# Optimization experiments

Hardware: AMD Instinct MI355X
Metric: run time of the kernel (lower is better)

Reference implementation:

```python
"""Hybrid decoder trunk: DEPTH pre-RMSNorm residual layers, each with
  (1) a parallel token-mixing block: one combined input projection feeds
      a differential-attention branch (T5 relative bias) and a forgetting-attention
      branch (FoX cumulative log-forget bias). Each branch is projected to D_MODEL,
      the two are merged by per-channel sigmoid gates computed from the same
      normalised input, then one output projection.
  (2) a PEER product-key expert-retrieval channel mixer (16384 single-neuron experts).
A final RMSNorm is applied at the end.
Input x: (BATCH, SEQ, D_MODEL) float32. Output: (BATCH, SEQ, D_MODEL).
"""
import math
import jax, jax.numpy as jnp
from jax import lax
import numpy as np

D_MODEL = 1024
BATCH = 8
SEQ = 2048
DEPTH = 2

HEAD_DIM = 64
N_DIFF_HEADS = 4
DIFF_V_DIM = 2 * HEAD_DIM
DIFF_QK = N_DIFF_HEADS * 2 * HEAD_DIM
DIFF_WIDTH = N_DIFF_HEADS * DIFF_V_DIM
N_FOX_HEADS = 8
FOX_WIDTH = N_FOX_HEADS * HEAD_DIM
N_BUCKETS = 32
MAX_DISTANCE = 128
Q_BLOCK = 128
N_KEYS = 128
N_EXPERTS = N_KEYS * N_KEYS
PEER_HEADS = 8
PEER_TOPK = 16
PEER_QDIM = 256
PEER_HALF = PEER_QDIM // 2
TOKEN_BLOCK = 128
EPS = 1e-6
IN_SIZES = (DIFF_QK, DIFF_QK, DIFF_WIDTH, FOX_WIDTH, FOX_WIDTH, FOX_WIDTH, N_FOX_HEADS, D_MODEL, D_MODEL)
IN_WIDTH = sum(IN_SIZES)


def rms_norm(x, g):
    xf = x.astype(jnp.float32)
    y = xf * lax.rsqrt(jnp.mean(xf * xf, axis=-1, keepdims=True) + EPS)
    return (y * g.astype(jnp.float32)).astype(x.dtype)


def t5_bucket(dist):
    n = jnp.maximum(dist, 0)
    max_exact = N_BUCKETS // 2
    nf = jnp.maximum(n, 1).astype(jnp.float32)
    large = max_exact + (jnp.log(nf / max_exact) / math.log(MAX_DISTANCE / max_exact)
                         * (N_BUCKETS - max_exact)).astype(jnp.int32)
    large = jnp.minimum(large, N_BUCKETS - 1)
    return jnp.where(n < max_exact, n, large)


def diff_attention(q, k, v, rel_bias, lam, lam_init, subln_g):
    B, S = q.shape[0], q.shape[1]
    scale = HEAD_DIM ** -0.5
    lf = lam.astype(jnp.float32)
    lam_full = jnp.exp(jnp.sum(lf[0] * lf[1])) - jnp.exp(jnp.sum(lf[2] * lf[3])) + lam_init
    outs = []
    for blk in range(S // Q_BLOCK):
        q0 = blk * Q_BLOCK
        end = q0 + Q_BLOCK
        logits = jnp.einsum('bqhmd,bkhmd->bhmqk', q[:, q0:end], k[:, :end]).astype(jnp.float32) * scale
        dist = (q0 + jnp.arange(Q_BLOCK))[:, None] - jnp.arange(end)[None, :]
        bias = jnp.transpose(rel_bias[t5_bucket(dist)], (2, 0, 1))[:, None]
        logits = jnp.where(dist >= 0, logits + bias.astype(jnp.float32), -jnp.inf)
        probs = jax.nn.softmax(logits, axis=-1)
        weights = probs[:, :, 0] - lam_full * probs[:, :, 1]
        outs.append(jnp.einsum('bhqk,bkhd->bqhd', weights.astype(v.dtype), v[:, :end]))
    o = jnp.concatenate(outs, axis=1)
    o = rms_norm(o, subln_g) * (1.0 - lam_init)
    return o.reshape(B, S, DIFF_WIDTH)


def forgetting_attention(q, k, v, f_logit):
    B, S = q.shape[0], q.shape[1]
    scale = HEAD_DIM ** -0.5
    c = jnp.swapaxes(jnp.cumsum(jax.nn.log_sigmoid(f_logit.astype(jnp.float32)), axis=1), 1, 2)
    outs = []
    for blk in range(S // Q_BLOCK):
        q0 = blk * Q_BLOCK
        end = q0 + Q_BLOCK
        logits = jnp.einsum('bqhd,bkhd->bhqk', q[:, q0:end], k[:, :end]).astype(jnp.float32) * scale
        decay = c[:, :, q0:end, None] - c[:, :, None, :end]
        dist = (q0 + jnp.arange(Q_BLOCK))[:, None] - jnp.arange(end)[None, :]
        logits = jnp.where(dist >= 0, logits + decay, -jnp.inf)
        probs = jax.nn.softmax(logits, axis=-1)
        outs.append(jnp.einsum('bhqk,bkhd->bqhd', probs.astype(v.dtype), v[:, :end]))
    return jnp.concatenate(outs, axis=1).reshape(B, S, FOX_WIDTH)


def peer_ffn(h, w_query, sub_keys, expert_u, expert_v):
    B, S, D = h.shape
    T = B * S
    t = h.reshape(T, D)
    q = (t @ w_query).reshape(T, PEER_HEADS, 2, PEER_HALF)
    s = jnp.einsum('thpd,pnd->thpn', q, sub_keys).astype(jnp.float32)
    top_s, top_i = lax.top_k(s, PEER_TOPK)
    cand_s = (top_s[:, :, 0, :, None] + top_s[:, :, 1, None, :]).reshape(T, PEER_HEADS, PEER_TOPK * PEER_TOPK)
    cand_i = (top_i[:, :, 0, :, None] * N_KEYS + top_i[:, :, 1, None, :]).reshape(T, PEER_HEADS, PEER_TOPK * PEER_TOPK)
    best_s, best_pos = lax.top_k(cand_s, PEER_TOPK)
    experts = jnp.take_along_axis(cand_i, best_pos, axis=-1).reshape(T, PEER_HEADS * PEER_TOPK)
    gates = jax.nn.softmax(best_s, axis=-1).reshape(T, PEER_HEADS * PEER_TOPK)
    nblk = T // TOKEN_BLOCK

    def expert_block(args):
        tb, eb, gb = args
        act = jax.nn.gelu(jnp.einsum('td,ted->te', tb, expert_u[eb]).astype(jnp.float32), approximate=False)
        return jnp.einsum('te,ted->td', (gb * act).astype(tb.dtype), expert_v[eb])

    out = lax.map(expert_block, (t.reshape(nblk, TOKEN_BLOCK, D),
                                 experts.reshape(nblk, TOKEN_BLOCK, -1),
                                 gates.reshape(nblk, TOKEN_BLOCK, -1)))
    return out.reshape(B, S, D)


def setup_inputs(seed: int = 0) -> dict:
    key = jax.random.key(seed)
    ks = jax.random.split(key, 17)
    nrm = lambda k, shape, scale: jax.random.normal(k, shape, jnp.float32) * scale
    return {
        "x": nrm(ks[0], (BATCH, SEQ, D_MODEL), 1.0),
        "norm1_g": 1.0 + nrm(ks[1], (DEPTH, D_MODEL), 0.02),
        "w_in": nrm(ks[2], (DEPTH, D_MODEL, IN_WIDTH), D_MODEL ** -0.5),
        "b_forget": 2.0 + nrm(ks[3], (DEPTH, N_FOX_HEADS), 0.1),
        "diff_lambda": nrm(ks[4], (DEPTH, 4, HEAD_DIM), 0.1),
        "diff_subln_g": 1.0 + nrm(ks[5], (DEPTH, DIFF_V_DIM), 0.02),
        "w_diff_o": nrm(ks[6], (DEPTH, DIFF_WIDTH, D_MODEL), DIFF_WIDTH ** -0.5),
        "w_fox_o": nrm(ks[7], (DEPTH, FOX_WIDTH, D_MODEL), FOX_WIDTH ** -0.5),
        "w_out": nrm(ks[8], (DEPTH, D_MODEL, D_MODEL), D_MODEL ** -0.5),
        "norm2_g": 1.0 + nrm(ks[9], (DEPTH, D_MODEL), 0.02),
        "w_query": nrm(ks[10], (DEPTH, D_MODEL, PEER_HEADS * PEER_QDIM), D_MODEL ** -0.5),
        "sub_keys": nrm(ks[11], (DEPTH, 2, N_KEYS, PEER_HALF), PEER_HALF ** -0.5),
        "expert_u": nrm(ks[12], (DEPTH, N_EXPERTS, D_MODEL), D_MODEL ** -0.5),
        "expert_v": nrm(ks[13], (DEPTH, N_EXPERTS, D_MODEL), (PEER_HEADS * PEER_TOPK) ** -0.5),
        "rel_bias": nrm(ks[14], (N_BUCKETS, N_DIFF_HEADS), 0.5),
        "final_norm_g": 1.0 + nrm(ks[15], (D_MODEL,), 0.02),
    }


def reference(x, norm1_g, w_in, b_forget, diff_lambda, diff_subln_g, w_diff_o, w_fox_o, w_out,
              norm2_g, w_query, sub_keys, expert_u, expert_v, rel_bias, final_norm_g):
    B, S, D = x.shape
    split_points = np.cumsum(IN_SIZES)[:-1].tolist()
    for layer in range(DEPTH):
        lam_init = 0.8 - 0.6 * math.exp(-0.3 * layer)
        h = rms_norm(x, norm1_g[layer])
        proj = h @ w_in[layer]
        dq, dk, dv, fq, fk, fv, ff, ga, gb = jnp.split(proj, split_points, axis=-1)
        y_diff = diff_attention(dq.reshape(B, S, N_DIFF_HEADS, 2, HEAD_DIM),
                                dk.reshape(B, S, N_DIFF_HEADS, 2, HEAD_DIM),
                                dv.reshape(B, S, N_DIFF_HEADS, DIFF_V_DIM),
                                rel_bias, diff_lambda[layer], lam_init, diff_subln_g[layer])
        y_fox = forgetting_attention(fq.reshape(B, S, N_FOX_HEADS, HEAD_DIM),
                                     fk.reshape(B, S, N_FOX_HEADS, HEAD_DIM),
                                     fv.reshape(B, S, N_FOX_HEADS, HEAD_DIM),
                                     ff + b_forget[layer])
        merged = jax.nn.sigmoid(ga) * (y_diff @ w_diff_o[layer]) + jax.nn.sigmoid(gb) * (y_fox @ w_fox_o[layer])
        x = x + merged @ w_out[layer]
        x = x + peer_ffn(rms_norm(x, norm2_g[layer]), w_query[layer], sub_keys[layer],
                         expert_u[layer], expert_v[layer])
    return rms_norm(x, final_norm_g)
```

## Files before the change

kernel.hip:

```cpp
#include <hip/hip_runtime.h>
#include <hip/hip_cooperative_groups.h>
#include <cstdio>
#include <cstdint>
#include <math.h>
namespace cg = cooperative_groups;
namespace pg8 {
#define PG8_LAS __attribute__((address_space(3)))
typedef unsigned short bf16_t;
typedef short bf16x8 __attribute__((ext_vector_type(8)));
typedef float f32x4 __attribute__((ext_vector_type(4)));
typedef unsigned u32x4 __attribute__((ext_vector_type(4)));
constexpr int BM = 256, BK = 64, HALF = 128, HTB = HALF * BK * 2  , STAGE_BYTES = 8 * HTB, NXCD = 8, WGM = 8;

__host__ __device__ __forceinline__ int lds_byte(int r, int c) { const int st = (r >> 4) * 2 + (c >> 5), rr = r & 15, cc = c & 31, ob = rr * 64 + cc * 2; return st * 1024 + (ob ^ (((ob >> 9) & 1) << 5)); }
__host__ __device__ __forceinline__ void stage_rc(int b, int& R, int& C) { const int st = b / 1024, sb = b % 1024, swz = sb ^ (((sb >> 9) & 1) << 5); R = (st >> 1) * 16 + swz / 64; C = (st & 1) * 32 + (swz % 64) / 2; }
__host__ __device__ __forceinline__ int perm32(int rho) { const int n = rho >> 4, i = rho & 15; return 8 * (i >> 2) + 4 * n + (i & 3); }

struct Unit { int pm, pn; };
struct Gemm { const bf16_t* A; const bf16_t* Bt; int M, N, K; };

struct StaticOrder {
    int nM, nN, nwg, G, c;
    __host__ __device__ void init(int M, int N, int G_, int c_) { nM = M / BM; nN = N / BM; nwg = nM * nN; G = G_; c = c_; }
    __host__ __device__ bool next(int i, Unit& u) const {
// ... 546 lines not shown
    return __builtin_fmaxf(__uint_as_float(rr[0]), __uint_as_float(rr[1])); }
__device__ __forceinline__ void fx_cmask(f32x16& p0, f32x16& p1, int jb, int qrel, int hi) {
    const int kb = 64 * jb + 4 * hi;
#pragma unroll
    for (int r = 0; r < 16; ++r) { const int kv = kb + (r & 3) + 8 * (r >> 2); if (kv > qrel) p0[r] = -INFINITY; if (kv + 32 > qrel) p1[r] = -INFINITY; } }

__device__ __forceinline__ void fox_unit(LAS unsigned char* lds, int tid, int b, int h, int qb, const bf16_t* Q, const bf16_t* K, const bf16_t* V, bf16_t* Y, const float* cum) {
    constexpr int QB = 256, SLOTB = 8192, LDS_K = 0, LDS_V = 3 * SLOTB, LDS_WS = 6 * SLOTB, LDS_TAB = LDS_WS + 2048, LDS_OST = LDS_TAB + 8192;
    constexpr float FTHR = 40.0f;
    int tid_ = tid; asm volatile("" : "+v"(tid_));
    const int lane = tid_ & 63, r32 = lane & 31, hi = lane >> 5, wid = __builtin_amdgcn_readfirstlane(tid_ >> 6);
    const int q0 = qb * QB, NT = (q0 + QB) / 64;
    const size_t rowbase = (size_t)b * S;
    const int hcol = h * 64;
    const bf16_t* Qw = Q + (rowbase + q0 + wid * 32) * 512 + hcol;
    const bf16_t* Kh = K + rowbase * 512 + hcol;
    const bf16_t* Vh = V + rowbase * 512 + hcol;
    const unsigned lds0 = (unsigned)(uintptr_t)lds;
    LAS float* wsf = (LAS float*)(lds + LDS_WS) + wid * 64;
    LAS float* tab = (LAS float*)(lds + LDS_TAB);
    const int qrel = wid * 32 + r32, qpos = q0 + qrel;
    const GAS float* cumg = (const GAS float*)cum;
    const bf16_t* ksrc = Kh + (size_t)(8 * wid + (lane & 7)) * 512 + (lane >> 3) * 8;
    const int vrow = lane >> 3, vslot = lane & 7;
    const int vchunk = (((vslot >> 2) ^ ((vrow >> 1) & 1)) << 2) | (vslot & 3);
    const bf16_t* vsrc = Vh + (size_t)(8 * wid + vrow) * 512 + vchunk * 8;
    const unsigned kdst = lds0 + LDS_K + wid * 1024, vdst = lds0 + LDS_V + wid * 1024;
#define FX_DMA_K(t, slot) glds16(ksrc + (size_t)(t) * 64 * 512, (unsigned)__builtin_amdgcn_readfirstlane(kdst + (slot)))
#define FX_DMA_V(t, slot) glds16(vsrc + (size_t)(t) * 64 * 512, (unsigned)__builtin_amdgcn_readfirstlane(vdst + (slot)))
    const int vq = (lane & 15) >> 2;
    const LAS unsigned char* vp0 = lds + LDS_V + ((lane >> 4) & 1) * 32 + (lane & 3) * 8 + (4 * hi + vq) * 128;
    const int vsw0 = ((vq >> 1) & 1) * 64, vsw1 = vsw0 ^ 64;
    const LAS unsigned char* kp0 = lds + LDS_K + (r32 >> 3) * 1024 + (r32 & 7) * 16 + hi * 128;
    const LAS float* cp0 = tab + 4 * hi;
    FX_DMA_K(0, 0); FX_DMA_V(0, 0); FX_DMA_K(1, SLOTB); FX_DMA_K(2, 2 * SLOTB);
    if (tid_ * 4 < q0 + QB) { const f32x4 c4 = ((const GAS f32x4*)cumg)[tid_]; ((LAS f32x4*)tab)[tid_] = (f32x4){-c4[0], -c4[1], -c4[2], -c4[3]}; }
    bf16x8 qr[4];
#pragma unroll
    for (int d0 = 0; d0 < 4; ++d0) qr[d0] = *(const GAS bf16x8*)(Qw + (size_t)r32 * 512 + d0 * 16 + hi * 8);
    float cq = cumg[qpos];
    asm volatile("" : "+v"(qr[0]), "+v"(qr[1]), "+v"(qr[2]), "+v"(qr[3]), "+v"(cq));
    float mhat = 0.f, l_reg = 0.f; f32x16 o[2]; o[0] = f32x16{}; o[1] = f32x16{};
    bool resc = false;
    f32x16 pA0, pA1, pB0, pB1; bf16x8 kf[8]; s16x4 vlo[8], vhi[8]; u32x4 pw0, pw1, pw2, pw3;
    int sl_prev = 0, sl_cur = 0, sl_next = SLOTB;
#define FX_ROT() do { sl_prev = sl_cur; sl_cur = sl_next; sl_next = (sl_next == 2 * SLOTB) ? 0 : sl_next + SLOTB; } while (0)
#define FX_EX(v) __builtin_amdgcn_exp2f((v) + nmh)
#define FX_RESC() do { if (resc) { _Pragma("unroll") for (int g_ = 0; g_ < 4; ++g_) { const f32x4 a4 = *(const LAS f32x4*)(wsf + 8 * g_ + 4 * hi); \
        _Pragma("unroll") for (int d_ = 0; d_ < 2; ++d_) { o[d_][4 * g_] *= a4[0]; o[d_][4 * g_ + 1] *= a4[1]; o[d_][4 * g_ + 2] *= a4[2]; o[d_][4 * g_ + 3] *= a4[3]; } } } } while (0)
#define FX_KLOAD2(kp, d0) do { kf[2 * (d0)] = *(const LAS bf16x8*)((kp) + (d0) * 256); kf[2 * (d0) + 1] = *(const LAS bf16x8*)((kp) + (d0) * 256 + 4096); } while (0)
#define FX_CLOAD(X0, X1, cp, g) do { const f32x4 c0_ = *(const LAS f32x4*)((cp) + 8 * (g)), c1_ = *(const LAS f32x4*)((cp) + 32 + 8 * (g)); \
        X0[4 * (g)] = c0_[0]; X0[4 * (g) + 1] = c0_[1]; X0[4 * (g) + 2] = c0_[2]; X0[4 * (g) + 3] = c0_[3]; X1[4 * (g)] = c1_[0]; X1[4 * (g) + 1] = c1_[1]; X1[4 * (g) + 2] = c1_[2]; X1[4 * (g) + 3] = c1_[3]; } while (0)
    FX_WAIT_BAR(3);
#pragma unroll
    for (int d0 = 0; d0 < 4; ++d0) FX_KLOAD2(kp0, d0);
#pragma unroll
    for (int g = 0; g < 4; ++g) FX_CLOAD(pA0, pA1, cp0, g);
    pA0 = ATT_MFMA(kf[0], qr[0], pA0); pA1 = ATT_MFMA(kf[1], qr[0], pA1); pA0 = ATT_MFMA(kf[2], qr[1], pA0); pA1 = ATT_MFMA(kf[3], qr[1], pA1);
    pA0 = ATT_MFMA(kf[4], qr[2], pA0); pA1 = ATT_MFMA(kf[5], qr[2], pA1); pA0 = ATT_MFMA(kf[6], qr[3], pA0); pA1 = ATT_MFMA(kf[7], qr[3], pA1);
    if (NT == 4) fx_cmask(pA0, pA1, 0, qrel, hi);
    { const float rm = fx_rowmax(pA0, pA1); mhat = rm + cq; const float nmh = cq - mhat;
#pragma unroll
      for (int r = 0; r < 16; ++r) { pA0[r] = FX_EX(pA0[r]); pA1[r] = FX_EX(pA1[r]); } }
    FX_WAIT_BAR(0);
    FX_DMA_K(3, 0); FX_DMA_V(1, SLOTB); FX_ROT();
#pragma unroll
    for (int d0 = 0; d0 < 4; ++d0) FX_KLOAD2(kp0 + sl_cur, d0);
#pragma unroll
    for (int g = 0; g < 4; ++g) FX_CLOAD(pB0, pB1, cp0 + 64, g);
    FX_WAIT_BAR(2);
#define FX_PKW(P, i) fx_cvtpk(P[i], P[i + 1])
#define FX_PAF(k) __builtin_bit_cast(bf16x8, pw##k)
#define FX_VFR(i) (bf16x8){vlo[i][0], vlo[i][1], vlo[i][2], vlo[i][3], vhi[i][0], vhi[i][1], vhi[i][2], vhi[i][3]}
#define FX_VRD(i) do { vlo[i] = vtr(vp_ + ((((i) >> 2) ? vsw1 : vsw0) + ((i) & 3) * 2048)); vhi[i] = vtr(vp_ + ((((i) >> 2) ? vsw1 : vsw0) + ((i) & 3) * 2048 + 1024)); } while (0)
#define FX_KRD(G, d0) do { if (G) { FX_KLOAD2(kp0 + sl_next, d0); FX_SBAR(); } } while (0)
#define FX_CRD(G, X0, X1, t, g) do { if (G) { FX_CLOAD(X0, X1, cp0 + 64 * ((t) + 1), g); FX_SBAR(); } } while (0)
#define FX_GAPA(MF, a0, a1, a2, a3, W0, W1, PW) do { MF; sacc += a0; sacc += a1; sacc += a2; sacc += a3; W0; W1; FX_PIN(PW); FX_PIN(sacc); FX_SBAR(); } while (0)
#define FX_GAPB(MF, X, i) do { MF; X[i] = FX_EX(X[i]); X[i + 1] = FX_EX(X[i + 1]); X[i + 2] = FX_EX(X[i + 2]); X[i + 3] = FX_EX(X[i + 3]); FX_PIN(X); FX_SBAR(); } while (0)
#define FX_STEP(C0, C1, P0, P1, t, MASK, GK, GV, GL) do { FX_SBAR(); \
    const LAS unsigned char* vp_ = vp0 + sl_prev; \
    FX_VRD(0); FX_SBAR(); float sacc = P0[0] + P0[1]; \
                       FX_GAPA(C0 = ATT_MFMA(kf[0], qr[0], C0), P0[2], P0[3], P0[4], P0[5],     pw0[0] = FX_PKW(P0, 0),  pw0[1] = FX_PKW(P0, 2),  pw0); \
    FX_VRD(4); FX_SBAR(); FX_GAPA(C1 = ATT_MFMA(kf[1], qr[0], C1), P0[6], P0[7], P0[8], P0[9],     pw0[2] = FX_PKW(P0, 4),  pw0[3] = FX_PKW(P0, 6),  pw0); \
    if (GK) { FX_DMA_K((t) + 3, sl_cur); FX_SBAR(); }                                                                \
    FX_VRD(1); FX_SBAR(); FX_GAPA(C0 = ATT_MFMA(kf[2], qr[1], C0),    P0[10], P0[11], P0[12], P0[13], pw1[0] = FX_PKW(P0, 8),  pw1[1] = FX_PKW(P0, 10), pw1); \
    FX_VRD(5); FX_SBAR(); FX_GAPA(C1 = ATT_MFMA(kf[3], qr[1], C1),    P0[14], P0[15], P1[0], P1[1],   pw1[2] = FX_PKW(P0, 12), pw1[3] = FX_PKW(P0, 14), pw1); \
    if (GV) { FX_DMA_V((t) + 1, sl_next); FX_SBAR(); } \
    FX_VRD(2); FX_SBAR(); FX_GAPA(C0 = ATT_MFMA(kf[4], qr[2], C0),    P1[2], P1[3], P1[4], P1[5],     pw2[0] = FX_PKW(P1, 0),  pw2[1] = FX_PKW(P1, 2),  pw2); \
    FX_VRD(6); FX_SBAR(); FX_GAPA(C1 = ATT_MFMA(kf[5], qr[2], C1),    P1[6], P1[7], P1[8], P1[9],     pw2[2] = FX_PKW(P1, 4),  pw2[3] = FX_PKW(P1, 6),  pw2); \
    FX_VRD(3); FX_SBAR(); FX_GAPA(C0 = ATT_MFMA(kf[6], qr[3], C0),    P1[10], P1[11], P1[12], P1[13], pw3[0] = FX_PKW(P1, 8),  pw3[1] = FX_PKW(P1, 10), pw3); \
    FX_VRD(7); FX_SBAR(); FX_GAPA(C1 = ATT_MFMA(kf[7], qr[3], C1),    P1[14], P1[15], 0.f, 0.f,       pw3[2] = FX_PKW(P1, 12), pw3[3] = FX_PKW(P1, 14), pw3); \
    l_reg += sacc; \
    if (MASK) fx_cmask(C0, C1, (t) - (NT - 4), qrel, hi); \
    { const float rm = fx_rowmax(C0, C1) + (cq - mhat); resc = false;                                      \
      if (__builtin_expect(__any(rm > FTHR), 0)) { const float dl = __builtin_fmaxf(rm, 0.f); mhat += dl;     \
          const float f = __builtin_amdgcn_exp2f(-dl); l_reg *= f; if (hi == 0) wsf[r32] = f; resc = true; } } \
    const float nmh = cq - mhat; FX_SBAR(); \
    FX_CRD(GL, P0, P1, t, 0); FX_GAPB(o[0] = ATT_MFMA(FX_PAF(0), FX_VFR(0), o[0]), C0, 0);  FX_CRD(GL, P0, P1, t, 1); FX_GAPB(o[1] = ATT_MFMA(FX_PAF(0), FX_VFR(4), o[1]), C0, 4); \
    FX_KRD(GL, 0); FX_GAPB(o[0] = ATT_MFMA(FX_PAF(1), FX_VFR(1), o[0]), C0, 8);  FX_KRD(GL, 1); FX_GAPB(o[1] = ATT_MFMA(FX_PAF(1), FX_VFR(5), o[1]), C0, 12); \
    FX_KRD(GL, 2); FX_GAPB(o[0] = ATT_MFMA(FX_PAF(2), FX_VFR(2), o[0]), C1, 0);  FX_KRD(GL, 3); FX_GAPB(o[1] = ATT_MFMA(FX_PAF(2), FX_VFR(6), o[1]), C1, 4); \
    FX_CRD(GL, P0, P1, t, 2); FX_GAPB(o[0] = ATT_MFMA(FX_PAF(3), FX_VFR(3), o[0]), C1, 8);  FX_CRD(GL, P0, P1, t, 3); FX_GAPB(o[1] = ATT_MFMA(FX_PAF(3), FX_VFR(7), o[1]), C1, 12); \
    } while (0)
    int t = 1;
    for (; t + 5 < NT; t += 2) {
        FX_STEP(pB0, pB1, pA0, pA1, t, false, true, true, true);     FX_WAIT_BAR(2); FX_RESC(); FX_ROT();
        FX_STEP(pA0, pA1, pB0, pB1, t + 1, false, true, true, true); FX_WAIT_BAR(2); FX_RESC(); FX_ROT();
    }
#define FX_ENDW(tt) do { if ((tt) + 3 < NT) { FX_WAIT_BAR(2); } else if ((tt) + 2 < NT) { FX_WAIT_BAR(1); } else { FX_WAIT_BAR(0); } } while (0)
    for (; t + 1 < NT; t += 2) {
        FX_STEP(pB0, pB1, pA0, pA1, t, true, (t + 3 < NT), (t + 1 < NT), (t + 1 < NT));         FX_ENDW(t);     FX_RESC(); FX_ROT();
        FX_STEP(pA0, pA1, pB0, pB1, t + 1, true, (t + 4 < NT), (t + 2 < NT), (t + 2 < NT));     FX_ENDW(t + 1); FX_RESC(); FX_ROT();
    }
    FX_STEP(pB0, pB1, pA0, pA1, NT - 1, true, false, false, false); FX_RESC();
    { float sacc = pB0[0] + pB0[1];
#pragma unroll
      for (int r = 2; r < 16; ++r) sacc += pB0[r];
#pragma unroll
      for (int r = 0; r < 16; ++r) sacc += pB1[r];
      l_reg += sacc;
      pw0 = (u32x4){FX_PKW(pB0, 0), FX_PKW(pB0, 2), FX_PKW(pB0, 4), FX_PKW(pB0, 6)}; pw1 = (u32x4){FX_PKW(pB0, 8), FX_PKW(pB0, 10), FX_PKW(pB0, 12), FX_PKW(pB0, 14)};
      pw2 = (u32x4){FX_PKW(pB1, 0), FX_PKW(pB1, 2), FX_PKW(pB1, 4), FX_PKW(pB1, 6)}; pw3 = (u32x4){FX_PKW(pB1, 8), FX_PKW(pB1, 10), FX_PKW(pB1, 12), FX_PKW(pB1, 14)};
      const LAS unsigned char* vp_ = vp0 + sl_cur;
#pragma unroll
      for (int i = 0; i < 8; ++i) FX_VRD(i);
      o[0] = ATT_MFMA(FX_PAF(0), FX_VFR(0), o[0]); o[1] = ATT_MFMA(FX_PAF(0), FX_VFR(4), o[1]); o[0] = ATT_MFMA(FX_PAF(1), FX_VFR(1), o[0]); o[1] = ATT_MFMA(FX_PAF(1), FX_VFR(5), o[1]);
      o[0] = ATT_MFMA(FX_PAF(2), FX_VFR(2), o[0]); o[1] = ATT_MFMA(FX_PAF(2), FX_VFR(6), o[1]); o[0] = ATT_MFMA(FX_PAF(3), FX_VFR(3), o[0]); o[1] = ATT_MFMA(FX_PAF(3), FX_VFR(7), o[1]); }
    { auto rr = __builtin_amdgcn_permlane32_swap(__float_as_uint(l_reg), __float_as_uint(l_reg), false, false); l_reg = __uint_as_float(rr[0]) + __uint_as_float(rr[1]); }
    if (hi == 0) wsf[32 + r32] = 1.0f / l_reg;
    asm volatile("s_waitcnt lgkmcnt(0)" ::: "memory");
    float rli[16];
#pragma unroll
    for (int g = 0; g < 4; ++g) { const f32x4 a4 = *(const LAS f32x4*)(wsf + 32 + 8 * g + 4 * hi); rli[4 * g] = a4[0]; rli[4 * g + 1] = a4[1]; rli[4 * g + 2] = a4[2]; rli[4 * g + 3] = a4[3]; }
    LAS bf16_t* stg = (LAS bf16_t*)(lds + LDS_OST) + wid * 2048;
#pragma unroll
    for (int db = 0; db < 2; ++db)
#pragma unroll
        for (int r = 0; r < 16; ++r) stg[crow(r, hi) * 64 + db * 32 + r32] = (bf16_t)f2bf(o[db][r] * rli[r]);
    asm volatile("s_waitcnt lgkmcnt(0)" ::: "memory");
    bf16_t* Yw = Y + (rowbase + q0 + wid * 32) * 512 + hcol;
#pragma unroll
    for (int i = 0; i < 4; ++i) { const int row = i * 8 + (lane >> 3), ch = lane & 7; const u32x4 v = *(const LAS u32x4*)(stg + row * 64 + ch * 8); *(GAS u32x4*)(Yw + (size_t)row * 512 + ch * 8) = v; }
    ATT_WAIT_BAR();
#undef FX_DMA_K
#undef FX_DMA_V
#undef FX_ROT
#undef FX_EX
#undef FX_RESC
#undef FX_KLOAD2
#undef FX_CLOAD
#undef FX_PKW
#undef FX_PAF
#undef FX_VFR
#undef FX_VRD
#undef FX_KRD
#undef FX_CRD
#undef FX_ENDW
#undef FX_GAPA
#undef FX_GAPB
#undef FX_STEP
}
__device__ __forceinline__ float fx_max3(float a, float b, float c) { float r; asm("v_max3_f32 %0, %1, %2, %3" : "=v"(r) : "v"(a), "v"(b), "v"(c)); return r; }
__device__ __forceinline__ void diff_unit(LAS unsigned char* lds, int tid, int b, int h, int qb, const bf16_t* Q, const bf16_t* K, const bf16_t* V, bf16_t* Y,
                                          const float* aux  , float lam, float lnscale, const float* subg) {
    constexpr int QB = 128, SLOTB = 16384, LDS_K = 0, LDS_V = 3 * SLOTB, LDS_WS = 6 * SLOTB, LDS_TAB = LDS_WS + 2048, LDS_OST = LDS_TAB + 2048;
    constexpr float DTHR = 48.0f;
    int tid_ = tid; asm volatile("" : "+v"(tid_));
    const int lane = tid_ & 63, r32 = lane & 31, hi = lane >> 5, wid = __builtin_amdgcn_readfirstlane(tid_ >> 6);
    const int qg = wid & 3, m = wid >> 2;
    const int q0 = qb * QB, NT = (q0 + QB) / 64;
    const size_t rowbase = (size_t)b * S;
    const int hcol = h * 128;
    const bf16_t* Qw = Q + (rowbase + q0 + qg * 32) * 512 + hcol + m * 64;
    const bf16_t* Kh = K + rowbase * 512 + hcol;
    const bf16_t* Vh = V + rowbase * 512 + hcol;
    const unsigned lds0 = (unsigned)(uintptr_t)lds;
// ... 140 lines not shown
        }
        ATT_WAIT_BAR();
        if (m == 0) {
            float ss[16];
#pragma unroll
            for (int r = 0; r < 16; ++r) ss[r] = 0.f;
#pragma unroll
            for (int db = 0; db < 4; ++db)
#pragma unroll
                for (int r = 0; r < 16; ++r) { const float v = o[db][r] * rli[r] - xch[(db * 16 + r) * 64 + lane]; o[db][r] = v; ss[r] += v * v; }
#pragma unroll
            for (int r = 0; r < 16; ++r) {
                float v = ss[r];
                v = sum32(v);
                ss[r] = rsqrtf(v * (1.0f / 128.0f) + EPS) * lnscale;
            }
            LAS bf16_t* stg = (LAS bf16_t*)(lds + LDS_OST) + qg * 4096;
#pragma unroll
            for (int db = 0; db < 4; ++db) { const float gd = ((const GAS float*)subg)[db * 32 + r32];
#pragma unroll
                for (int r = 0; r < 16; ++r) stg[crow(r, hi) * 128 + db * 32 + r32] = (bf16_t)f2bf(o[db][r] * ss[r] * gd); }
            asm volatile("s_waitcnt lgkmcnt(0)" ::: "memory");
            bf16_t* Yw = Y + (rowbase + q0 + qg * 32) * 512 + hcol;
#pragma unroll
            for (int i = 0; i < 8; ++i) { const int row = i * 4 + (lane >> 4), ch = lane & 15; const u32x4 v = *(const LAS u32x4*)(stg + row * 128 + ch * 8); *(GAS u32x4*)(Yw + (size_t)row * 512 + ch * 8) = v; }
        }
    }
    ATT_WAIT_BAR();
#undef DF_DMA_K
#undef DF_DMA_V
#undef DF_ROT
#undef DF_EX
#undef DF_RESC
#undef DF_KLOAD2
#undef DF_CINIT
#undef DF_DECIDE
#undef DF_DECIDE2
#undef DF_PKW
#undef DF_PAF
#undef DF_VFR
#undef DF_VRD
#undef DF_VRD2
#undef DF_KRD
#undef DF_GAPA
#undef DF_GAPB
#undef DF_STEP
#undef DF_WAIT_BAR
#undef DF_AFTER
#undef DF_ENDW
}
}

__device__ __forceinline__ void ph_attention(Frame& F, const bf16_t* QKV, const float* BT, const float* CUM, const float* lamv, const float* subg, float lam_init, bf16_t* YD, bf16_t* YF) {
    const int vcu = (F.G % 8 == 0) ? (F.bid % 8) * (F.G / 8) + F.bid / 8 : F.bid;
    const float l01 = wave_sum(lamv[F.lane] * lamv[64 + F.lane]), l23 = wave_sum(lamv[128 + F.lane] * lamv[192 + F.lane]);
    const float lam = expf(l01) - expf(l23) + lam_init;
    for (int pi = vcu; pi < 256; pi += F.G) {
        const int bh = pi >> 3, s = pi & 7, b = bh >> 2, h = bh & 3;
        for (int k = 0; k < 2; ++k) {
            att::diff_unit(F.lds, F.tid, b, h, k == 0 ? 15 - s : s, QKV, QKV + (size_t)T * 512, QKV + (size_t)2 * T * 512, YD, BT + h * 129, lam, 1.0f - lam_init, subg);
        }
    }
    for (int pi = vcu; pi < 256; pi += F.G) {
        const int bh = pi >> 2, s = pi & 3, b = bh >> 3, h = bh & 7;
        for (int k = 0; k < 2; ++k) {
            att::fox_unit(F.lds, F.tid, b, h, k == 0 ? 7 - s : s, QKV + (size_t)3 * T * 512, QKV + (size_t)4 * T * 512, QKV + (size_t)5 * T * 512, YF, CUM + (size_t)bh * S);
        }
    }
}
namespace peer {
typedef float f32x2 __attribute__((ext_vector_type(2)));
typedef unsigned v6u __attribute__((ext_vector_type(6)));
typedef unsigned u32x2 __attribute__((ext_vector_type(2)));
typedef float v32f __attribute__((ext_vector_type(32)));
constexpr float USCALE = 64.f, VSCALE = 23.f;
constexpr int ROWB = 768;
constexpr size_t TBL_BYTES = (size_t)NEXP * ROWB;

__device__ __forceinline__ unsigned e2m3_code(float x) {
    const float a = fminf(fabsf(x), 7.5f);
    float c = a < 2.f ? __builtin_rintf(a * 8.f) : (a < 4.f ? 16.f + __builtin_rintf((a - 2.f) * 4.f) : 24.f + __builtin_rintf((a - 4.f) * 2.f));
    return (unsigned)c | (x < 0.f ? 32u : 0u);
}
__device__ __forceinline__ void convert_tables(Frame& F, const float* eu, const float* ev, unsigned char* dst) {
    const size_t nch = (size_t)DEPTH * NEXP * D / 2048;
    const size_t per_l = (size_t)NEXP * D / 32;
    const int lane = F.lane;
    LAS unsigned char* stg = F.lds + F.wave * 9216;
    for (int which = 0; which < 2; ++which) {
        const GAS f32x4* src = (const GAS f32x4*)(which == 0 ? eu : ev);
        const float sc = which == 0 ? USCALE : VSCALE;
        f32x4 in_[8], nx_[8];
        size_t ch = (size_t)F.gw;
        if (ch < nch) {
#pragma unroll
            for (int k = 0; k < 8; ++k) in_[k] = src[ch * 512 + k * 64 + lane];
        }
        for (; ch < nch; ch += (size_t)F.ngw) {
            const size_t chn = ch + (size_t)F.ngw;
            if (chn < nch) {
#pragma unroll
                for (int k = 0; k < 8; ++k) nx_[k] = src[chn * 512 + k * 64 + lane];
            }
#pragma unroll
            for (int k = 0; k < 8; ++k) { const int pidx = k * 64 + lane; *(LAS f32x4*)(stg + pidx * 16 + (pidx >> 3) * 16) = in_[k]; }
            asm volatile("s_waitcnt lgkmcnt(0)" ::: "memory");
            const size_t i = ch * 64 + lane;
            const size_t l = i / per_l, r = i % per_l;
            unsigned o[7];
#pragma unroll
            for (int w = 0; w < 7; ++w) o[w] = 0u;
#pragma unroll
            for (int k = 0; k < 8; ++k) {
                const f32x4 v = *(const LAS f32x4*)(stg + lane * 144 + k * 16) * sc;
#pragma unroll
                for (int e = 0; e < 4; ++e) {
                    const int idx = k * 4 + e, pos = 6 * idx, w = pos >> 5, sh = pos & 31;
                    const unsigned c = e2m3_code(v[e]);
                    o[w] |= c << sh;
                    if (sh > 26) o[w + 1] |= c >> (32 - sh);
                }
            }
            asm volatile("s_waitcnt lgkmcnt(0)" ::: "memory");
            GAS u32x2* d2 = (GAS u32x2*)(dst + (l * 2 + which) * TBL_BYTES + r * 24);
            d2[0] = (u32x2){o[0], o[1]}; d2[1] = (u32x2){o[2], o[3]}; d2[2] = (u32x2){o[4], o[5]};
#pragma unroll
            for (int k = 0; k < 8; ++k) in_[k] = nx_[k];
        }
    }
}

__device__ __forceinline__ float allreduce16(float s) {
    s += __builtin_bit_cast(float, __builtin_amdgcn_update_dpp(0, __builtin_bit_cast(int, s), 0xB1, 0xF, 0xF, false));
    s += __builtin_bit_cast(float, __builtin_amdgcn_update_dpp(0, __builtin_bit_cast(int, s), 0x4E, 0xF, 0xF, false));
    s += __builtin_bit_cast(float, __builtin_amdgcn_update_dpp(0, __builtin_bit_cast(int, s), 0x141, 0xF, 0xF, false));
    s += __builtin_bit_cast(float, __builtin_amdgcn_update_dpp(0, __builtin_bit_cast(int, s), 0x140, 0xF, 0xF, false));
    return s;
}
__device__ __forceinline__ v32f dec32(unsigned a, unsigned b, unsigned c, unsigned d, unsigned e, unsigned f) { return __builtin_amdgcn_cvt_scalef32_pk32_f32_fp6((v6u){a, b, c, d, e, f}, 1.0f); }

template <int MODE>
__device__ __forceinline__ void ph_peer_gather(Frame& F, const bf16_t* HNp, const float* g2pp, const float* SSPp, const int* EXPIp, const float* GATEp, const unsigned char* EU6p, const unsigned char* EV6p, float* XRp,
                                               const float* gnp, bf16_t* HNoutp, const float* wffp, const float* bfgp, float* logfp, float* outp) {
    const int lane0 = F.lane;
    LAS float* wl = (LAS float*)F.lds;
    if (MODE == 1) {
        const GAS float* wff = (const GAS float*)wffp;
        for (int k = F.tid; k < D; k += NTHREADS) {
            const f32x4 w0 = *(const GAS f32x4*)(wff + (size_t)k * INW + 3072), w1 = *(const GAS f32x4*)(wff + (size_t)k * INW + 3076);
            const int ln = ((k >> 5) & 31) + 32 * ((k >> 4) & 1), slot = (((k >> 2) & 3) * 64 + ln) * 4 + (k & 3);
            wl[0 * D + slot] = w0[0]; wl[1 * D + slot] = w0[1]; wl[2 * D + slot] = w0[2]; wl[3 * D + slot] = w0[3]; wl[4 * D + slot] = w1[0]; wl[5 * D + slot] = w1[1]; wl[6 * D + slot] = w1[2]; wl[7 * D + slot] = w1[3];
        }
        __syncthreads();
    }
    const unsigned char* wsb0 = (const unsigned char*)HNp - WS_HN;
    const GAS unsigned char* EU6 = (const GAS unsigned char*)EU6p; const GAS unsigned char* EV6 = (const GAS unsigned char*)EV6p;
    const GAS float* g2p = (const GAS float*)g2pp;
    int pi0 = 0, pi1 = 0; float pg0 = 0.f, pg1 = 0.f, pss = 0.f;
#define PEER_PREF(tt, ln, wb) do { const GAS int* ei_ = (const GAS int*)((wb) + WS_EXPI) + (size_t)(tt) * 128 + (ln); const GAS float* ga_ = (const GAS float*)((wb) + WS_GATE) + (size_t)(tt) * 128 + (ln); \
        pi0 = ei_[0]; pi1 = ei_[64]; pg0 = ga_[0]; pg1 = ga_[64]; pss = ((ln) < 16) ? ((const GAS float*)((wb) + WS_SSP))[(size_t)(tt) * 16 + (ln)] : 0.f; } while (0)
    if (F.gw < T) PEER_PREF(F.gw, lane0, wsb0);
    for (int t = F.gw; t < T; t += F.ngw) {
        int lane = lane0; asm volatile("" : "+v"(lane));
        const unsigned char* wsb = opq(wsb0);
        const GAS bf16_t* HN = (const GAS bf16_t*)(wsb + WS_HN); GAS float* XR = (GAS float*)(wsb + WS_XR);
        const int r32 = lane & 31, hi = lane >> 5;
        int idx0 = pi0, idx1 = pi1; float gate0 = pg0, gate1 = pg1; const float ssv0 = pss;
        if (t + F.ngw < T) PEER_PREF(t + F.ngw, lane, wsb);
        {
            unsigned k0 = ((unsigned)idx0 << 7) | (unsigned)lane, k1 = ((unsigned)idx1 << 7) | (unsigned)(64 + lane);
#pragma unroll
            for (int kk = 2; kk <= 128; kk <<= 1) {
#pragma unroll
                for (int j = kk >> 1; j > 0; j >>= 1) {
                    if (j == 64) { const unsigned lo = k0 < k1 ? k0 : k1, hi2 = k0 < k1 ? k1 : k0; k0 = lo; k1 = hi2; }
                    else {
                        const unsigned p0 = (unsigned)bperm_i(lane ^ j, (int)k0), p1 = (unsigned)bperm_i(lane ^ j, (int)k1);
                        const bool lower = (lane & j) == 0;
                        const bool up0 = (lane & kk) == 0 || kk == 128, up1 = ((64 + lane) & kk) == 0 || kk == 128;
                        const bool kmin0 = (lower == up0), kmin1 = (lower == up1);
                        k0 = kmin0 ? (k0 < p0 ? k0 : p0) : (k0 > p0 ? k0 : p0);
                        k1 = kmin1 ? (k1 < p1 ? k1 : p1) : (k1 > p1 ? k1 : p1);
                    }
                }
            }
            const int s0 = (int)(k0 & 127u), s1 = (int)(k1 & 127u);
            const float ga0 = bperm_f(s0 & 63, gate0), gb0 = bperm_f(s0 & 63, gate1), ga1 = bperm_f(s1 & 63, gate0), gb1 = bperm_f(s1 & 63, gate1);
            gate0 = s0 < 64 ? ga0 : gb0; gate1 = s1 < 64 ? ga1 : gb1;
            idx0 = (int)(k0 >> 7); idx1 = (int)(k1 >> 7);
        }
        float cv0 = 0.f, cv1 = 0.f;
        {
            f32x2 tu[16];
            u32x2 ub[4][3];
#define PEER_ULOAD(s, slot) do { const int ix_ = bperm_i((lane & 32) + ((s) & 31), ((s) >> 5) ? idx1 : idx0); \
            const GAS u32x2* p_ = (const GAS u32x2*)(EU6 + (size_t)ix_ * ROWB + r32 * 24); ub[slot][0] = p_[0]; ub[slot][1] = p_[1]; ub[slot][2] = p_[2]; } while (0)
#define PEER_UCOMP(s, slot) do { f32x2 a0_ = {0.f, 0.f}, a1_ = {0.f, 0.f}; \
            { const v32f g_ = dec32(ub[slot][0][0], ub[slot][0][1], ub[slot][1][0], ub[slot][1][1], ub[slot][2][0], ub[slot][2][1]); \
              _Pragma("unroll") for (int j = 0; j < 16; j += 2) { a0_ = (f32x2){g_[2 * j], g_[2 * j + 1]} * tu[j] + a0_; a1_ = (f32x2){g_[2 * j + 2], g_[2 * j + 3]} * tu[j + 1] + a1_; } } \
            const float tot_ = sum32((a0_[0] + a0_[1]) + (a1_[0] + a1_[1])); \
            if (((s) >> 5) == 0) { if (r32 == ((s) & 31)) cv0 = tot_; } else { if (r32 == ((s) & 31)) cv1 = tot_; } } while (0)
            asm volatile("" ::: "memory");
            v4u trow[4];
#pragma unroll
            for (int q = 0; q < 4; ++q) trow[q] = ((const GAS v4u*)(HN + (size_t)t * D + r32 * 32))[q];
            PEER_ULOAD(0, 0); PEER_ULOAD(1, 1); PEER_ULOAD(2, 2);
            {
              const float ssv = sum32(ssv0);
              const float rsn = rsqrtf(__builtin_bit_cast(float, __builtin_amdgcn_readlane(__builtin_bit_cast(int, ssv), 0)) * (1.0f / D) + EPS);
              const GAS f32x4* gq = (const GAS f32x4*)(g2p + r32 * 32);
#pragma unroll
              for (int q = 0; q < 4; ++q) { const v4u a = trow[q]; const f32x4 ga = gq[2 * q] * rsn, gb = gq[2 * q + 1] * rsn;
                  tu[q * 4 + 0] = (f32x2){__uint_as_float(a[0] << 16) * ga[0], __uint_as_float(a[0] & 0xffff0000u) * ga[1]};
                  tu[q * 4 + 1] = (f32x2){__uint_as_float(a[1] << 16) * ga[2], __uint_as_float(a[1] & 0xffff0000u) * ga[3]};
                  tu[q * 4 + 2] = (f32x2){__uint_as_float(a[2] << 16) * gb[0], __uint_as_float(a[2] & 0xffff0000u) * gb[1]};
                  tu[q * 4 + 3] = (f32x2){__uint_as_float(a[3] << 16) * gb[2], __uint_as_float(a[3] & 0xffff0000u) * gb[3]}; } }
            for (int s0 = 0; s0 < 60; s0 += 4) {
                PEER_ULOAD(s0 + 3, 3); PEER_UCOMP(s0, 0);
                PEER_ULOAD(s0 + 4, 0); PEER_UCOMP(s0 + 1, 1);
                PEER_ULOAD(s0 + 5, 1); PEER_UCOMP(s0 + 2, 2);
                PEER_ULOAD(s0 + 6, 2); PEER_UCOMP(s0 + 3, 3);
            }
            PEER_ULOAD(63, 3); PEER_UCOMP(60, 0); PEER_UCOMP(61, 1); PEER_UCOMP(62, 2); PEER_UCOMP(63, 3);
#undef PEER_ULOAD
#undef PEER_UCOMP
        }
        float c0, c1;
        { const float x0 = cv0 * (1.0f / USCALE), x1 = cv1 * (1.0f / USCALE);
          c0 = gate0 * (0.5f * x0 * (1.0f + erff(x0 * 0.70710678118654752f))) * (1.0f / VSCALE);
          c1 = gate1 * (0.5f * x1 * (1.0f + erff(x1 * 0.70710678118654752f))) * (1.0f / VSCALE); }
        f32x2 acc[16];
#pragma unroll
        for (int k = 0; k < 16; ++k) acc[k] = (f32x2){0.f, 0.f};
        u32x2 vb[6][3];
#define PEER_VLOAD(s, slot) do { const int sl_ = (lane & 32) + ((s) & 31); const int ix_ = bperm_i(sl_, ((s) >> 5) ? idx1 : idx0); \
            const GAS u32x2* p_ = (const GAS u32x2*)(EV6 + (size_t)ix_ * ROWB + r32 * 24); vb[slot][0] = p_[0]; vb[slot][1] = p_[1]; vb[slot][2] = p_[2]; } while (0)
#define PEER_VCOMP(s, slot) do { const int sl_ = (lane & 32) + ((s) & 31); const float c_ = bperm_f(sl_, ((s) >> 5) ? c1 : c0); const f32x2 cc_ = {c_, c_}; \
            const v32f g_ = dec32(vb[slot][0][0], vb[slot][0][1], vb[slot][1][0], vb[slot][1][1], vb[slot][2][0], vb[slot][2][1]); \
            _Pragma("unroll") for (int j = 0; j < 16; ++j) acc[j] = (f32x2){g_[2 * j], g_[2 * j + 1]} * cc_ + acc[j]; } while (0)
#pragma unroll
        for (int k = 0; k < 5; ++k) PEER_VLOAD(k, k);
        for (int s0 = 0; s0 < 54; s0 += 6) {
#pragma unroll
            for (int k = 0; k < 6; ++k) { PEER_VLOAD(s0 + k + 5, (k + 5) % 6); PEER_VCOMP(s0 + k, k); }
        }
#pragma unroll
        for (int k = 0; k < 5; ++k) { PEER_VLOAD(59 + k, (k + 5) % 6); PEER_VCOMP(54 + k, k); }
#pragma unroll
        for (int k = 0; k < 5; ++k) PEER_VCOMP(59 + k, (k + 5) % 6);
#undef PEER_VLOAD
#undef PEER_VCOMP
        float pv[16];
#pragma unroll
        for (int j = 0; j < 8; ++j) {
            const float mx = hi ? acc[8 + j][0] : acc[j][0], my = hi ? acc[8 + j][1] : acc[j][1];
            const float ox = hi ? acc[j][0] : acc[8 + j][0], oy = hi ? acc[j][1] : acc[8 + j][1];
            pv[2 * j] = mx + bperm_f(lane ^ 32, ox); pv[2 * j + 1] = my + bperm_f(lane ^ 32, oy);
        }
        int e0 = r32 * 32 + hi * 16; asm volatile("" : "+v"(e0));
        GAS f32x4* xp = (GAS f32x4*)(XR + (size_t)t * D + e0);
        f32x4 xv[4];
#pragma unroll
        for (int j = 0; j < 4; ++j) xv[j] = xp[j];
        float ss = 0.f;
#pragma unroll
        for (int j = 0; j < 4; ++j) { xv[j][0] += pv[4 * j]; xv[j][1] += pv[4 * j + 1]; xv[j][2] += pv[4 * j + 2]; xv[j][3] += pv[4 * j + 3];
            ss += xv[j][0] * xv[j][0] + xv[j][1] * xv[j][1] + xv[j][2] * xv[j][2] + xv[j][3] * xv[j][3]; }
        if (MODE != 2) {
#pragma unroll
            for (int j = 0; j < 4; ++j) xp[j] = xv[j];
        }
        ss = wave_sum(ss);
        const float rs = rsqrtf(ss * (1.0f / D) + EPS);
        const GAS f32x4* gp = (const GAS f32x4*)(gnp + e0);
#pragma unroll
        for (int j = 0; j < 4; ++j) { const f32x4 gg = gp[j]; xv[j] = xv[j] * gg * rs; }
        if (MODE == 2) {
            GAS f32x4* op = (GAS f32x4*)(outp + (size_t)t * D + e0);
#pragma unroll
            for (int j = 0; j < 4; ++j) op[j] = xv[j];
        } else {
            v4u h0, h1;
            h0[0] = pk2(xv[0][0], xv[0][1]); h0[1] = pk2(xv[0][2], xv[0][3]); h0[2] = pk2(xv[1][0], xv[1][1]); h0[3] = pk2(xv[1][2], xv[1][3]);
            h1[0] = pk2(xv[2][0], xv[2][1]); h1[1] = pk2(xv[2][2], xv[2][3]); h1[2] = pk2(xv[3][0], xv[3][1]); h1[3] = pk2(xv[3][2], xv[3][3]);
            GAS v4u* hp = (GAS v4u*)((GAS bf16_t*)(wsb + WS_HN) + (size_t)t * D + e0); hp[0] = h0; hp[1] = h1;
            float a[8];
#pragma unroll
            for (int q = 0; q < 8; ++q) { float s = 0.f;
#pragma unroll
                for (int j = 0; j < 4; ++j) { const f32x4 w = *(const LAS f32x4*)(wl + q * D + (j * 64 + lane) * 4); s += (xv[j][0] * w[0] + xv[j][1] * w[1]) + (xv[j][2] * w[2] + xv[j][3] * w[3]); }
                a[q] = wave_sum(s); }
            if (lane < 8) {
                float f = lane == 0 ? a[0] : lane == 1 ? a[1] : lane == 2 ? a[2] : lane == 3 ? a[3] : lane == 4 ? a[4] : lane == 5 ? a[5] : lane == 6 ? a[6] : a[7];
                f += bfgp[lane];
                ((GAS float*)(wsb + WS_LOGF))[(size_t)t * 8 + lane] = fminf(f, 0.f) - log1pf(expf(-fabsf(f)));
            }
        }
    }
}
}
namespace route {
typedef float f32x16 __attribute__((ext_vector_type(16)));
typedef unsigned u32x2 __attribute__((ext_vector_type(2)));
constexpr int KROW = 272;
constexpr int KIMG = 128 * KROW;
constexpr int OFF_SLOT = 2 * KIMG;

#define RT_CE(a, b) do { const float hi_ = fmaxf(a, b), lo_ = fminf(a, b); a = hi_; b = lo_; } while (0)
template <int BASE> __device__ __forceinline__ void sort16(float (&v)[64]) {
    constexpr int NET[60][2] = {{0, 13}, {1, 12}, {2, 15}, {3, 14}, {4, 8}, {5, 6}, {7, 11}, {9, 10},   {0, 5}, {1, 7}, {2, 9}, {3, 4}, {6, 13}, {8, 14}, {10, 15}, {11, 12},
                                {0, 1}, {2, 3}, {4, 5}, {6, 8}, {7, 9}, {10, 11}, {12, 13}, {14, 15},   {0, 2}, {1, 3}, {4, 10}, {5, 11}, {6, 7}, {8, 9}, {12, 14}, {13, 15},
                                {1, 2}, {3, 12}, {4, 6}, {5, 7}, {8, 10}, {9, 11}, {13, 14},   {1, 4}, {2, 6}, {5, 8}, {7, 10}, {9, 13}, {11, 14},   {2, 4}, {3, 6}, {9, 12}, {11, 13},
                                {3, 5}, {6, 8}, {7, 9}, {10, 12},   {3, 4}, {5, 6}, {7, 8}, {9, 10}, {11, 12},   {6, 7}, {8, 9}};
#pragma unroll
    for (int c = 0; c < 60; ++c) RT_CE(v[BASE + NET[c][0]], v[BASE + NET[c][1]]);
}
template <int A, int B> __device__ __forceinline__ void merge16(float (&v)[64]) {
#pragma unroll
    for (int i = 0; i < 16; ++i) v[A + i] = fmaxf(v[A + i], v[B + 15 - i]);
#pragma unroll
    for (int j = 8; j > 0; j >>= 1)
#pragma unroll
        for (int i = 0; i < 16; ++i) { const int l = i ^ j; if (l > i) RT_CE(v[A + i], v[A + l]); }
}
__device__ __forceinline__ void top16_of_64(float (&v)[64]) { sort16<0>(v); sort16<16>(v); sort16<32>(v); sort16<48>(v); merge16<0, 16>(v); merge16<32, 48>(v); merge16<0, 32>(v); }

__device__ __forceinline__ void ph_route(Frame& F, const pg8::StaticOrder& So, const bf16_t* QPp, const float* SKp, int* EXPIp, float* GATEp) {
    const int lane = F.lane, r32 = lane & 31, hi = lane >> 5;
    const GAS bf16_t* QP = (const GAS bf16_t*)QPp; const GAS float* SK = (const GAS float*)SKp;
    {
        f32x4 k4[16];
#pragma unroll
        for (int q = 0; q < 16; ++q) k4[q] = *(const GAS f32x4*)(SK + (size_t)(F.tid + q * NTHREADS) * 4);
#pragma unroll
        for (int q = 0; q < 16; ++q) {
            const int e = (F.tid + q * NTHREADS) * 4, p = e >> 14, n = (e >> 7) & 127, d = e & 127;
            u32x2 o; o[0] = pk2(k4[q][0], k4[q][1]); o[1] = pk2(k4[q][2], k4[q][3]);
            *(LAS u32x2*)(F.lds + p * KIMG + n * KROW + d * 2) = o;
        }
    }
    __syncthreads();
    LAS unsigned* slot = (LAS unsigned*)(F.lds + OFF_SLOT + F.wave * 8192) + lane;
    pg8::Unit u_;
    for (int ui = 0; So.next(ui, u_); ++ui) {
        const int tile = u_.pm * 8 + F.wave, h = u_.pn;
        const int tok = tile * 32 + r32;
        float s01[2][16];
#pragma unroll
        for (int p = 0; p < 2; ++p) {
            bf16x8 qf[8];
#pragma unroll
            for (int ks = 0; ks < 8; ++ks) qf[ks] = *(const GAS bf16x8*)(QP + (size_t)tok * 2048 + h * 256 + p * 128 + ks * 16 + hi * 8);
            f32x16 acc[4];
#pragma unroll
            for (int kb = 0; kb < 4; ++kb) acc[kb] = f32x16{};
            const LAS unsigned char* kbase = F.lds + p * KIMG + r32 * KROW + hi * 16;
#pragma unroll
            for (int ks = 0; ks < 8; ++ks)
#pragma unroll
                for (int kb = 0; kb < 4; ++kb) {
                    const bf16x8 a = *(const LAS bf16x8*)(kbase + kb * 32 * KROW + ks * 32);
                    acc[kb] = __builtin_amdgcn_mfma_f32_32x32x16_bf16(a, qf[ks], acc[kb], 0, 0, 0);
                }
            float v[64];
#pragma unroll
            for (int kb = 0; kb < 4; ++kb)
#pragma unroll
                for (int r = 0; r < 16; ++r) {
                    const unsigned n = (unsigned)(32 * kb + (r & 3) + 8 * (r >> 2)) + 4u * (unsigned)hi;
                    v[kb * 16 + r] = __uint_as_float((__float_as_uint(acc[kb][r]) & 0xFFFFFF80u) | n);
                }
            top16_of_64(v);
            float w[16];
#pragma unroll
            for (int i = 0; i < 16; ++i) w[i] = bperm_f(lane ^ 32, v[15 - i]);
#pragma unroll
            for (int i = 0; i < 16; ++i) v[i] = fmaxf(v[i], w[i]);
#pragma unroll
            for (int j = 8; j > 0; j >>= 1)
#pragma unroll
// ... 154 lines not shown
```

Measured before the change: 1.849 ms.

## Defer layer-1 expert table conversion into PEER loop and regroup FoX DMA issue

The expert-table fp32-to-e2m3 conversion now only handles layer 0 up front. Layer 1's chunks are converted inside the layer-0 PEER token loop (MODE 1), interleaved per token, with leftovers finished after the loop. This hides conversion bandwidth behind PEER compute instead of paying it serially. Separately, the forgetting-attention step issues its K and V DMA loads together after the QK MFMAs rather than spread between them, trading some overlap for fewer barriers.

```diff
diff --git a/kernel.hip b/kernel.hip
--- a/kernel.hip
+++ b/kernel.hip
@@ -652,15 +652,14 @@
     FX_VRD(0); FX_SBAR(); float sacc = P0[0] + P0[1]; \
                        FX_GAPA(C0 = ATT_MFMA(kf[0], qr[0], C0), P0[2], P0[3], P0[4], P0[5],     pw0[0] = FX_PKW(P0, 0),  pw0[1] = FX_PKW(P0, 2),  pw0); \
     FX_VRD(4); FX_SBAR(); FX_GAPA(C1 = ATT_MFMA(kf[1], qr[0], C1), P0[6], P0[7], P0[8], P0[9],     pw0[2] = FX_PKW(P0, 4),  pw0[3] = FX_PKW(P0, 6),  pw0); \
-    if (GK) { FX_DMA_K((t) + 3, sl_cur); FX_SBAR(); }                                                                \
     FX_VRD(1); FX_SBAR(); FX_GAPA(C0 = ATT_MFMA(kf[2], qr[1], C0),    P0[10], P0[11], P0[12], P0[13], pw1[0] = FX_PKW(P0, 8),  pw1[1] = FX_PKW(P0, 10), pw1); \
     FX_VRD(5); FX_SBAR(); FX_GAPA(C1 = ATT_MFMA(kf[3], qr[1], C1),    P0[14], P0[15], P1[0], P1[1],   pw1[2] = FX_PKW(P0, 12), pw1[3] = FX_PKW(P0, 14), pw1); \
-    if (GV) { FX_DMA_V((t) + 1, sl_next); FX_SBAR(); } \
     FX_VRD(2); FX_SBAR(); FX_GAPA(C0 = ATT_MFMA(kf[4], qr[2], C0),    P1[2], P1[3], P1[4], P1[5],     pw2[0] = FX_PKW(P1, 0),  pw2[1] = FX_PKW(P1, 2),  pw2); \
     FX_VRD(6); FX_SBAR(); FX_GAPA(C1 = ATT_MFMA(kf[5], qr[2], C1),    P1[6], P1[7], P1[8], P1[9],     pw2[2] = FX_PKW(P1, 4),  pw2[3] = FX_PKW(P1, 6),  pw2); \
     FX_VRD(3); FX_SBAR(); FX_GAPA(C0 = ATT_MFMA(kf[6], qr[3], C0),    P1[10], P1[11], P1[12], P1[13], pw3[0] = FX_PKW(P1, 8),  pw3[1] = FX_PKW(P1, 10), pw3); \
     FX_VRD(7); FX_SBAR(); FX_GAPA(C1 = ATT_MFMA(kf[7], qr[3], C1),    P1[14], P1[15], 0.f, 0.f,       pw3[2] = FX_PKW(P1, 12), pw3[3] = FX_PKW(P1, 14), pw3); \
     l_reg += sacc; \
+    if (GK) FX_DMA_K((t) + 3, sl_cur); if (GV) FX_DMA_V((t) + 1, sl_next);                                \
     if (MASK) fx_cmask(C0, C1, (t) - (NT - 4), qrel, hi); \
     { const float rm = fx_rowmax(C0, C1) + (cq - mhat); resc = false;                                      \
       if (__builtin_expect(__any(rm > FTHR), 0)) { const float dl = __builtin_fmaxf(rm, 0.f); mhat += dl;     \
@@ -967,8 +966,38 @@
     float c = a < 2.f ? __builtin_rintf(a * 8.f) : (a < 4.f ? 16.f + __builtin_rintf((a - 2.f) * 4.f) : 24.f + __builtin_rintf((a - 4.f) * 2.f));
     return (unsigned)c | (x < 0.f ? 32u : 0u);
 }
+__device__ __forceinline__ void convert_chunk(const float* eu, const float* ev, unsigned char* dst, LAS unsigned char* stg, int lane, int which, size_t ch) {
+    const size_t per_l = (size_t)NEXP * D / 32;
+    const GAS f32x4* src = (const GAS f32x4*)(which == 0 ? eu : ev);
+    const float sc = which == 0 ? USCALE : VSCALE;
+    f32x4 in_[8];
+#pragma unroll
+    for (int k = 0; k < 8; ++k) in_[k] = src[ch * 512 + k * 64 + lane];
+#pragma unroll
+    for (int k = 0; k < 8; ++k) { const int pidx = k * 64 + lane; *(LAS f32x4*)(stg + pidx * 16 + (pidx >> 3) * 16) = in_[k]; }
+    asm volatile("s_waitcnt lgkmcnt(0)" ::: "memory");
+    const size_t i = ch * 64 + lane;
+    const size_t l = i / per_l, r = i % per_l;
+    unsigned o[7];
+#pragma unroll
+    for (int w = 0; w < 7; ++w) o[w] = 0u;
+#pragma unroll
+    for (int k = 0; k < 8; ++k) {
+        const f32x4 v = *(const LAS f32x4*)(stg + lane * 144 + k * 16) * sc;
+#pragma unroll
+        for (int e = 0; e < 4; ++e) {
+            const int idx = k * 4 + e, pos = 6 * idx, w = pos >> 5, sh = pos & 31;
+            const unsigned c = e2m3_code(v[e]);
+            o[w] |= c << sh;
+            if (sh > 26) o[w + 1] |= c >> (32 - sh);
+        }
+    }
+    asm volatile("s_waitcnt lgkmcnt(0)" ::: "memory");
+    GAS u32x2* d2 = (GAS u32x2*)(dst + (l * 2 + which) * TBL_BYTES + r * 24);
+    d2[0] = (u32x2){o[0], o[1]}; d2[1] = (u32x2){o[2], o[3]}; d2[2] = (u32x2){o[4], o[5]};
+}
 __device__ __forceinline__ void convert_tables(Frame& F, const float* eu, const float* ev, unsigned char* dst) {
-    const size_t nch = (size_t)DEPTH * NEXP * D / 2048;
+    const size_t nch = (size_t)NEXP * D / 2048;
     const size_t per_l = (size_t)NEXP * D / 32;
     const int lane = F.lane;
     LAS unsigned char* stg = F.lds + F.wave * 9216;
@@ -1045,6 +1074,7 @@
 #define PEER_PREF(tt, ln, wb) do { const GAS int* ei_ = (const GAS int*)((wb) + WS_EXPI) + (size_t)(tt) * 128 + (ln); const GAS float* ga_ = (const GAS float*)((wb) + WS_GATE) + (size_t)(tt) * 128 + (ln); \
         pi0 = ei_[0]; pi1 = ei_[64]; pg0 = ga_[0]; pg1 = ga_[64]; pss = ((ln) < 16) ? ((const GAS float*)((wb) + WS_SSP))[(size_t)(tt) * 16 + (ln)] : 0.f; } while (0)
     if (F.gw < T) PEER_PREF(F.gw, lane0, wsb0);
+    size_t cvc = (size_t)F.gw;
     for (int t = F.gw; t < T; t += F.ngw) {
         int lane = lane0; asm volatile("" : "+v"(lane));
         const unsigned char* wsb = opq(wsb0);
@@ -1181,6 +1211,15 @@
                 ((GAS float*)(wsb + WS_LOGF))[(size_t)t * 8 + lane] = fminf(f, 0.f) - log1pf(expf(-fabsf(f)));
             }
         }
+        if (MODE == 1) {
+            constexpr size_t NCHL = (size_t)NEXP * D / 2048;
+            if (cvc < 2 * NCHL) { int lc_ = lane; asm volatile("" : "+v"(lc_));
+                peer::convert_chunk(ARG_IN(12), ARG_IN(13), (unsigned char*)(opq(wsb0) + WS_EXP), F.lds + 32768 + F.wave * 9216, lc_, (int)(cvc / NCHL), NCHL + cvc % NCHL); cvc += (size_t)F.ngw; }
+        }
+    }
+    if (MODE == 1) {
+        constexpr size_t NCHL = (size_t)NEXP * D / 2048;
+        for (; cvc < 2 * NCHL; cvc += (size_t)F.ngw) { int lc_ = lane0; asm volatile("" : "+v"(lc_)); peer::convert_chunk(ARG_IN(12), ARG_IN(13), (unsigned char*)(opq(wsb0) + WS_EXP), F.lds + 32768 + F.wave * 9216, lc_, (int)(cvc / NCHL), NCHL + cvc % NCHL); }
     }
 }
 }
```

Result: no change. 1.844 ms (-0.3%).
